# Optimization experiments

Hardware: AMD Instinct MI355X
Metric: run time of the kernel (lower is better)

## Reference

```python
"""Two layers of a hybrid autoregressive decoder trunk with parallel head groups.

Per layer (sandwich RMSNorm around every sub-layer):
  1. macaron half-step SwiGLU FFN:  h += 0.5 * post(ffn1(pre(h)))
  2. parallel token mixing: one combined input projection of pre(h), whose columns are
     partitioned among three head groups that all read the same normalised input:
       A multi-scale causal pooling mixer (4 channel groups, trailing windows 2/4/8/16)
       B forgetting attention (FoX): softmax logits + cumulative log forget-gate bias
       C MoBA block-sparse attention: top-3 past 256-blocks (by q . mean k) + own block,
         keys/values gathered; T5 relative-position bias (shared across layers)
     outputs concatenated over head groups -> one output projection -> post-norm -> residual
  3. macaron half-step SwiGLU FFN:  h += 0.5 * post(ffn2(pre(h)))
  4. per-layer input embedding: h += post(sigmoid(pre(h) @ Wg) * (p[i] @ Wp))

Inputs: x (BATCH, SEQ, D_MODEL) f32, p (DEPTH, BATCH, SEQ, 256) f32, weights.
Output: (BATCH, SEQ, D_MODEL).
"""
import math
import jax, jax.numpy as jnp
from jax import lax

D_MODEL = 2048
BATCH = 8
SEQ = 2048
DEPTH = 2

PLE_DIM = 256
HEAD_DIM = 128
POOL_WIDTH = D_MODEL // 4
POOL_WINDOWS = (2, 4, 8, 16)
POOL_GROUP = POOL_WIDTH // len(POOL_WINDOWS)
FOX_HEADS = (D_MODEL - POOL_WIDTH) // (2 * HEAD_DIM)
FOX_WIDTH = FOX_HEADS * HEAD_DIM
MOBA_HEADS = FOX_HEADS
MOBA_WIDTH = MOBA_HEADS * HEAD_DIM
MOBA_BLOCK = 256
MOBA_TOPK = 3
MOBA_QCHUNK = 16
FOX_QBLOCK = 128
REL_BUCKETS = 32
REL_MAX_EXACT = REL_BUCKETS // 2
REL_MAX_DIST = 128
D_FF = 5632
IN_WIDTH = POOL_WIDTH + 3 * FOX_WIDTH + FOX_HEADS + 3 * MOBA_WIDTH
EPS = 1e-6


def rms_norm(x, g):
    xf = x.astype(jnp.float32)
    y = xf * lax.rsqrt(jnp.mean(xf * xf, axis=-1, keepdims=True) + EPS)
    return (y * g.astype(jnp.float32)).astype(x.dtype)


def swiglu(x, w_gate, w_up, w_down):
    return (jax.nn.silu(x @ w_gate) * (x @ w_up)) @ w_down


def t5_bucket(dist):
    n = jnp.maximum(dist, 0)
    nf = jnp.maximum(n, 1).astype(jnp.float32)
    large = REL_MAX_EXACT + (jnp.log(nf / REL_MAX_EXACT) / math.log(REL_MAX_DIST / REL_MAX_EXACT)
                             * (REL_BUCKETS - REL_MAX_EXACT)).astype(jnp.int32)
    large = jnp.minimum(large, REL_BUCKETS - 1)
    return jnp.where(n < REL_MAX_EXACT, n, large)


def pool_mixer(v, pool_w, pool_scale):
    B, S, _ = v.shape
    vf = v.astype(jnp.float32)
    cs = jnp.cumsum(vf, axis=1)
    tpos = jnp.arange(S, dtype=jnp.float32)
    outs = []
    for g, w in enumerate(POOL_WINDOWS):
        lo, hi = g * POOL_GROUP, (g + 1) * POOL_GROUP
        csg = cs[..., lo:hi]
        prev = jnp.pad(csg, ((0, 0), (w, 0), (0, 0)))[:, :S]
        cnt = jnp.minimum(tpos + 1.0, float(w))[None, :, None]
        d = ((csg - prev) / cnt - vf[..., lo:hi]).astype(v.dtype)
        outs.append(d @ pool_w[g])
    return jnp.concatenate(outs, axis=-1) * pool_scale


def fox_attention(q, k, v, log_f):
    B, S, H, D = q.shape
    scale = D ** -0.5
    c = jnp.cumsum(log_f, axis=1).transpose(0, 2, 1)
    outs = []
    for i in range(S // FOX_QBLOCK):
        s0, s1 = i * FOX_QBLOCK, (i + 1) * FOX_QBLOCK
        sc = jnp.einsum('bqhd,bkhd->bhqk', q[:, s0:s1], k[:, :s1]).astype(jnp.float32) * scale
        sc = sc + c[:, :, s0:s1, None] - c[:, :, None, :s1]
        mask = jnp.arange(s0, s1)[:, None] >= jnp.arange(s1)[None, :]
        sc = jnp.where(mask, sc, -jnp.inf)
        pr = jax.nn.softmax(sc, axis=-1).astype(v.dtype)
        outs.append(jnp.einsum('bhqk,bkhd->bqhd', pr, v[:, :s1]))
    return jnp.concatenate(outs, axis=1)


def moba_attention(q, k, v, rel_bias):
    B, S, H, D = q.shape
    nb = -(-S // MOBA_BLOCK)
    s_pad = nb * MOBA_BLOCK
    pad = ((0, 0), (0, s_pad - S), (0, 0), (0, 0))
    k_pad = jnp.pad(k, pad)
    v_pad = jnp.pad(v, pad)
    k_blk = k_pad.reshape(B, nb, MOBA_BLOCK, H, D)
    k_mean = jnp.mean(k_blk.astype(jnp.float32), axis=2)
    kb = k_blk.transpose(0, 3, 1, 2, 4)
    vb = v_pad.reshape(B, nb, MOBA_BLOCK, H, D).transpose(0, 3, 1, 2, 4)
    k_sel = min(MOBA_TOPK, nb)
    scale = D ** -0.5
    b_idx = jnp.arange(B)[:, None, None, None]
    h_idx = jnp.arange(H)[None, None, :, None]
    blk_ar = jnp.arange(nb)
    in_blk = jnp.arange(MOBA_BLOCK)
    QC = MOBA_QCHUNK

    def chunk(ci):
        t0 = ci * QC
        own = t0 // MOBA_BLOCK
        qc = lax.dynamic_slice_in_dim(q, t0, QC, axis=1)
        tpos = t0 + jnp.arange(QC)
        gate = jnp.einsum('bqhd,bnhd->bqhn', qc.astype(jnp.float32), k_mean)
        gate = jnp.where(blk_ar < own, gate, -jnp.inf)
        _, idx = lax.top_k(gate, k_sel)
        valid = idx < own
        kg = kb[b_idx, h_idx, idx]
        vg = vb[b_idx, h_idx, idx]
        s_sel = jnp.einsum('bqhd,bqhnkd->bqhnk', qc, kg).astype(jnp.float32) * scale
        kpos = idx[..., None] * MOBA_BLOCK + in_blk
        dist = tpos[None, :, None, None, None] - kpos
        s_sel = s_sel + rel_bias[t5_bucket(dist), h_idx[..., None]].astype(jnp.float32)
        s_sel = jnp.where(valid[..., None], s_sel, -jnp.inf)
        k_own = lax.dynamic_slice_in_dim(k_pad, own * MOBA_BLOCK, MOBA_BLOCK, axis=1)
        v_own = lax.dynamic_slice_in_dim(v_pad, own * MOBA_BLOCK, MOBA_BLOCK, axis=1)
        s_own = jnp.einsum('bqhd,bkhd->bqhk', qc, k_own).astype(jnp.float32) * scale
        dist_own = tpos[:, None] - (own * MOBA_BLOCK + in_blk)[None, :]
        bias_own = rel_bias[t5_bucket(dist_own)].astype(jnp.float32).transpose(0, 2, 1)
        s_own = jnp.where((dist_own >= 0)[:, None, :], s_own + bias_own, -jnp.inf)
        scores = jnp.concatenate([s_sel.reshape(B, QC, H, k_sel * MOBA_BLOCK), s_own], axis=-1)
        pr = jax.nn.softmax(scores, axis=-1).astype(v.dtype)
        p_sel = pr[..., :k_sel * MOBA_BLOCK].reshape(B, QC, H, k_sel, MOBA_BLOCK)
        p_own = pr[..., k_sel * MOBA_BLOCK:]
        return (jnp.einsum('bqhnk,bqhnkd->bqhd', p_sel, vg)
                + jnp.einsum('bqhk,bkhd->bqhd', p_own, v_own))

    out = lax.map(chunk, jnp.arange(S // QC))
    return out.transpose(1, 0, 2, 3, 4).reshape(B, S, H, D)


def setup_inputs(seed: int = 0) -> dict:
    key = jax.random.key(seed)
    ks = jax.random.split(key, 32)
    f32 = jnp.float32

    def nrm(k, shape, fan_in):
        return jax.random.normal(k, shape, f32) * (fan_in ** -0.5)

    def gain(k, shape):
        return 1.0 + 0.05 * jax.random.normal(k, shape, f32)

    return {
        "x": jax.random.normal(ks[0], (BATCH, SEQ, D_MODEL), f32),
        "p": jax.random.normal(ks[1], (DEPTH, BATCH, SEQ, PLE_DIM), f32),
        "rel_bias": 0.5 * jax.random.normal(ks[2], (REL_BUCKETS, MOBA_HEADS), f32),
        "ffn1_pre_g": gain(ks[3], (DEPTH, D_MODEL)),
        "ffn1_post_g": gain(ks[4], (DEPTH, D_MODEL)),
        "ffn1_w_gate": nrm(ks[5], (DEPTH, D_MODEL, D_FF), D_MODEL),
        "ffn1_w_up": nrm(ks[6], (DEPTH, D_MODEL, D_FF), D_MODEL),
        "ffn1_w_down": nrm(ks[7], (DEPTH, D_FF, D_MODEL), D_FF),
        "mix_pre_g": gain(ks[8], (DEPTH, D_MODEL)),
        "mix_post_g": gain(ks[9], (DEPTH, D_MODEL)),
        "w_in": nrm(ks[10], (DEPTH, D_MODEL, IN_WIDTH), D_MODEL),
        "fox_forget_bias": jax.random.uniform(ks[11], (DEPTH, FOX_HEADS), f32, 1.0, 4.0),
        "pool_w": nrm(ks[12], (DEPTH, len(POOL_WINDOWS), POOL_GROUP, POOL_GROUP), POOL_GROUP),
        "pool_scale": gain(ks[13], (DEPTH, POOL_WIDTH)),
        "w_out": nrm(ks[14], (DEPTH, D_MODEL, D_MODEL), D_MODEL),
        "ffn2_pre_g": gain(ks[15], (DEPTH, D_MODEL)),
        "ffn2_post_g": gain(ks[16], (DEPTH, D_MODEL)),
        "ffn2_w_gate": nrm(ks[17], (DEPTH, D_MODEL, D_FF), D_MODEL),
        "ffn2_w_up": nrm(ks[18], (DEPTH, D_MODEL, D_FF), D_MODEL),
        "ffn2_w_down": nrm(ks[19], (DEPTH, D_FF, D_MODEL), D_FF),
        "ple_pre_g": gain(ks[20], (DEPTH, D_MODEL)),
        "ple_post_g": gain(ks[21], (DEPTH, D_MODEL)),
        "ple_w_gate": nrm(ks[22], (DEPTH, D_MODEL, D_MODEL), D_MODEL),
        "ple_w_proj": nrm(ks[23], (DEPTH, PLE_DIM, D_MODEL), PLE_DIM),
    }


def reference(x, p, rel_bias, ffn1_pre_g, ffn1_post_g, ffn1_w_gate, ffn1_w_up, ffn1_w_down,
              mix_pre_g, mix_post_g, w_in, fox_forget_bias, pool_w, pool_scale, w_out,
              ffn2_pre_g, ffn2_post_g, ffn2_w_gate, ffn2_w_up, ffn2_w_down,
              ple_pre_g, ple_post_g, ple_w_gate, ple_w_proj):
    B, S, _ = x.shape
    o_fq = POOL_WIDTH
    o_fk = o_fq + FOX_WIDTH
    o_fv = o_fk + FOX_WIDTH
    o_ff = o_fv + FOX_WIDTH
    o_mq = o_ff + FOX_HEADS
    o_mk = o_mq + MOBA_WIDTH
    o_mv = o_mk + MOBA_WIDTH
    h = x
    for i in range(DEPTH):
        f = swiglu(rms_norm(h, ffn1_pre_g[i]), ffn1_w_gate[i], ffn1_w_up[i], ffn1_w_down[i])
        h = h + 0.5 * rms_norm(f, ffn1_post_g[i])
        u = rms_norm(h, mix_pre_g[i])
        z = u @ w_in[i]
        y_pool = pool_mixer(z[..., :o_fq], pool_w[i], pool_scale[i])
        fq = z[..., o_fq:o_fk].reshape(B, S, FOX_HEADS, HEAD_DIM)
        fk = z[..., o_fk:o_fv].reshape(B, S, FOX_HEADS, HEAD_DIM)
        fv = z[..., o_fv:o_ff].reshape(B, S, FOX_HEADS, HEAD_DIM)
        log_f = jax.nn.log_sigmoid(z[..., o_ff:o_mq].astype(jnp.float32)
                                   + fox_forget_bias[i].astype(jnp.float32))
        y_fox = fox_attention(fq, fk, fv, log_f).reshape(B, S, FOX_WIDTH)
        mq = z[..., o_mq:o_mk].reshape(B, S, MOBA_HEADS, HEAD_DIM)
        mk = z[..., o_mk:o_mv].reshape(B, S, MOBA_HEADS, HEAD_DIM)
        mv = z[..., o_mv:].reshape(B, S, MOBA_HEADS, HEAD_DIM)
        y_moba = moba_attention(mq, mk, mv, rel_bias).reshape(B, S, MOBA_WIDTH)
        y = jnp.concatenate([y_pool, y_fox, y_moba], axis=-1) @ w_out[i]
        h = h + rms_norm(y, mix_post_g[i])
        f = swiglu(rms_norm(h, ffn2_pre_g[i]), ffn2_w_gate[i], ffn2_w_up[i], ffn2_w_down[i])
        h = h + 0.5 * rms_norm(f, ffn2_post_g[i])
        g = jax.nn.sigmoid(rms_norm(h, ple_pre_g[i]) @ ple_w_gate[i])
        e = p[i] @ ple_w_proj[i]
        h = h + rms_norm(g * e, ple_post_g[i])
    return h
```

## Files before the change

### kernel.hip

```cpp
#include <hip/hip_runtime.h>
#include <hip/hip_cooperative_groups.h>
#include <cstdio>
#include <cstdint>
namespace cg = cooperative_groups;
__device__ __forceinline__ int tid_launder() { int t = threadIdx.x; asm volatile("" : "+v"(t)); return t; }
#define TIDX tid_launder()
#ifndef WT_STORES
#define WT_STORES 0
#endif
typedef unsigned wt_u32x4 __attribute__((ext_vector_type(4)));
typedef unsigned wt_u32x2 __attribute__((ext_vector_type(2)));
__device__ __forceinline__ void st16(void* p, wt_u32x4 v) {
#if WT_STORES
    asm volatile("global_store_dwordx4 %0, %1, off sc1\n\ts_nop 1" :: "v"(p), "v"(v) : "memory");
#else
    *(wt_u32x4*)p = v;
#endif
}
__device__ __forceinline__ void st8(void* p, wt_u32x2 v) {
#if WT_STORES
    asm volatile("global_store_dwordx2 %0, %1, off sc1\n\ts_nop 1" :: "v"(p), "v"(v) : "memory");
#else
    *(wt_u32x2*)p = v;
#endif
}
#ifndef N_LAUNCH_MODE
#define N_LAUNCH_MODE 1
#endif
namespace pg8 {
#define PG8_LAS __attribute__((address_space(3)))
typedef unsigned short bf16_t;
typedef short bf16x8 __attribute__((ext_vector_type(8)));
typedef float f32x4 __attribute__((ext_vector_type(4)));
typedef unsigned u32x4 __attribute__((ext_vector_type(4)));
constexpr int BM = 256, BK = 64, HALF = 128, HTB = HALF * BK * 2  , STAGE_BYTES = 8 * HTB, NXCD = 8, WGM = 8;

__host__ __device__ __forceinline__ int lds_byte(int r, int c) { const int st = (r >> 4) * 2 + (c >> 5), rr = r & 15, cc = c & 31, ob = rr * 64 + cc * 2; return st * 1024 + (ob ^ (((ob >> 9) & 1) << 5)); }
__host__ __device__ __forceinline__ void stage_rc(int b, int& R, int& C) { const int st = b / 1024, sb = b % 1024, swz = sb ^ (((sb >> 9) & 1) << 5); R = (st >> 1) * 16 + swz / 64; C = (st & 1) * 32 + (swz % 64) / 2; }
__host__ __device__ __forceinline__ int perm32(int rho) { const int n = rho >> 4, i = rho & 15; return 8 * (i >> 2) + 4 * n + (i & 3); }

struct Unit { int pm, pn; };
struct Gemm { const bf16_t* A; const bf16_t* Bt; int M, N, K, ld; };

struct StaticOrder {
    int nM, nN, nwg, G, c, wgm;
    __host__ __device__ void init(int M, int N, int G_, int c_, int wgm_ = WGM) { nM = M / BM; nN = N / BM; nwg = nM * nN; G = G_; c = c_; wgm = wgm_; }
    __host__ __device__ bool next(int i, Unit& u) const {
        const long L = (long)i * G + c; if (L >= nwg) return false;
        int wgid = (int)L; { const int q = nwg / NXCD, r = nwg % NXCD, xcd = wgid % NXCD, off = wgid / NXCD; wgid = (xcd < r ? xcd * (q + 1) : r * (q + 1) + (xcd - r) * q) + off; }
        const int nig = wgm * nN, gid = wgid / nig, fm = gid * wgm, gsz = (nM - fm) < wgm ? (nM - fm) : wgm;
        u.pm = fm + ((wgid % nig) % gsz); u.pn = (wgid % nig) / gsz; return true;
    }
    __device__ __forceinline__ void a_ready(const Unit&) const {}
    __device__ __forceinline__ void done(const Unit&) const {}
};

__device__ __forceinline__ unsigned cvt_pk_bf16(float lo, float hi) { unsigned r; asm volatile("v_cvt_pk_bf16_f32 %0, %1, %2" : "=v"(r) : "v"(lo), "v"(hi)); return r; }
__device__ __forceinline__ float silu_mul(float g, float u) { const float e = __builtin_amdgcn_exp2f(-1.4426950408889634f * g); return g * u * __builtin_amdgcn_rcpf(1.0f + e); }
__device__ __forceinline__ float sigmoidf_(float g) { const float e = __builtin_amdgcn_exp2f(-1.4426950408889634f * g); return __builtin_amdgcn_rcpf(1.0f + e); }
__device__ __forceinline__ float bf_lo(unsigned v) { return __uint_as_float(v << 16); }
__device__ __forceinline__ float bf_hi(unsigned v) { return __uint_as_float(v & 0xffff0000u); }
struct EpiSwiGLU {
    static constexpr bool PERM = true, AFTER_DRAIN = false;
    bf16_t* O; int ldc; const float* r2;
    __device__ __forceinline__ void operator()(const f32x4 (&acc)[2][2][4][2], const Unit& u, int wr, int wc, int fr_, int fq_) const {
        const int t_ = TIDX, fr = t_ & 15, fq = (t_ >> 4) & 3;
        const int row0 = u.pm * BM + wr * 64 + fr, col0 = u.pn * HALF + wc * 32 + 8 * fq;
#pragma unroll
        for (int ai = 0; ai < 2; ++ai)
#pragma unroll
            for (int m = 0; m < 4; ++m) {
                bf16_t* rowp = O + (size_t)(row0 + ai * HALF + m * 16) * ldc + col0;
                const f32x4 g0 = acc[ai][0][m][0], g1 = acc[ai][0][m][1], u0 = acc[ai][1][m][0], u1 = acc[ai][1][m][1];
                u32x4 w;
                w.x = cvt_pk_bf16(silu_mul(g0[0], u0[0]), silu_mul(g0[1], u0[1])); w.y = cvt_pk_bf16(silu_mul(g0[2], u0[2]), silu_mul(g0[3], u0[3]));
                w.z = cvt_pk_bf16(silu_mul(g1[0], u1[0]), silu_mul(g1[1], u1[1])); w.w = cvt_pk_bf16(silu_mul(g1[2], u1[2]), silu_mul(g1[3], u1[3]));
                st16(rowp, w);
            }
    }
};
template <bool KSUM> struct EpiBf16P {
    static constexpr bool PERM = true, AFTER_DRAIN = false;
    bf16_t* O; int ldc; float* ksum; const float* r2;
    __device__ __forceinline__ void operator()(const f32x4 (&acc)[2][2][4][2], const Unit& u, int wr, int wc, int fr_, int fq_) const {
        const int t_ = TIDX, fr = t_ & 15, fq = (t_ >> 4) & 3;
        const int row0 = u.pm * BM + wr * 64 + fr, col0 = u.pn * BM + wc * 32 + 8 * fq;
#pragma unroll
        for (int ai = 0; ai < 2; ++ai)
#pragma unroll
            for (int m = 0; m < 4; ++m) {
                bf16_t* rowp = O + (size_t)(row0 + ai * HALF + m * 16) * ldc + col0;
#pragma unroll
                for (int bj = 0; bj < 2; ++bj) { const f32x4 v0 = acc[ai][bj][m][0], v1 = acc[ai][bj][m][1];
                    u32x4 w; w.x = cvt_pk_bf16(v0[0], v0[1]); w.y = cvt_pk_bf16(v0[2], v0[3]); w.z = cvt_pk_bf16(v1[0], v1[1]); w.w = cvt_pk_bf16(v1[2], v1[3]);
                    st16(rowp + bj * HALF, w); }
            }
        if constexpr (KSUM) {
            if (u.pn >= 14 && u.pn < 17) {
#pragma unroll
                for (int bj = 0; bj < 2; ++bj)
#pragma unroll
                    for (int n = 0; n < 2; ++n) {
                        f32x4 s = (f32x4){0.f, 0.f, 0.f, 0.f};
#pragma unroll
                        for (int ai = 0; ai < 2; ++ai)
#pragma unroll
                            for (int m = 0; m < 4; ++m) s += acc[ai][bj][m][n];
#pragma unroll
                        for (int e = 0; e < 4; ++e) { float v = s[e]; v += __shfl_xor(v, 1); v += __shfl_xor(v, 2); v += __shfl_xor(v, 4); v += __shfl_xor(v, 8); s[e] = v; }
                        if (fr == 0) *(f32x4*)(ksum + (size_t)(u.pm * 2 + wr) * 768 + (u.pn - 14) * BM + bj * HALF + wc * 32 + 8 * fq + 4 * n) = s;
                    }
            }
        }
    }
};
struct EpiBf16Mul {
    static constexpr bool PERM = true, AFTER_DRAIN = false;
    bf16_t* O; int ldc; const bf16_t* E; const float* r2;
    __device__ __forceinline__ void operator()(const f32x4 (&acc)[2][2][4][2], const Unit& u, int wr, int wc, int fr_, int fq_) const {
        const int t_ = TIDX, fr = t_ & 15, fq = (t_ >> 4) & 3;
        const int row0 = u.pm * BM + wr * 64 + fr, col0 = u.pn * BM + wc * 32 + 8 * fq;
#pragma unroll
        for (int ai = 0; ai < 2; ++ai)
#pragma unroll
            for (int m = 0; m < 4; ++m) { const size_t off = (size_t)(row0 + ai * HALF + m * 16) * ldc + col0;
#pragma unroll
                for (int bj = 0; bj < 2; ++bj) { const f32x4 v0 = acc[ai][bj][m][0], v1 = acc[ai][bj][m][1];
                    const u32x4 ev = *(const u32x4*)(E + off + bj * HALF);
                    u32x4 w;
                    w.x = cvt_pk_bf16(sigmoidf_(v0[0]) * bf_lo(ev.x), sigmoidf_(v0[1]) * bf_hi(ev.x)); w.y = cvt_pk_bf16(sigmoidf_(v0[2]) * bf_lo(ev.y), sigmoidf_(v0[3]) * bf_hi(ev.y));
                    w.z = cvt_pk_bf16(sigmoidf_(v1[0]) * bf_lo(ev.z), sigmoidf_(v1[1]) * bf_hi(ev.z)); w.w = cvt_pk_bf16(sigmoidf_(v1[2]) * bf_lo(ev.w), sigmoidf_(v1[3]) * bf_hi(ev.w));
                    st16(O + off + bj * HALF, w); } }
    }
};
template <class Epi, class Sched, bool ALIGN_EPI = false, bool SP2 = false>
__device__ __forceinline__ void gemm_phase(PG8_LAS unsigned char* lds, const Gemm g, const Sched& S, const Epi& E) {
    const int tid = TIDX, wid = __builtin_amdgcn_readfirstlane(tid >> 6), lane = tid & 63, wr = wid >> 2, wc = wid & 3, fr = lane & 15, fq = lane >> 4;
    const int K = g.K, nt = K / BK, LD = g.ld;
    unsigned voffA[2], voffB[2];
#pragma unroll
    for (int i = 0; i < 2; ++i) { int R, C; stage_rc(tid * 16 + i * 8192, R, C); const int Rb = Epi::PERM ? ((R & ~31) + perm32(R & 31)) : R;
        voffA[i] = (unsigned)(R * LD + C) * 2u; voffB[i] = (unsigned)(Rb * LD + C) * 2u; }
    const size_t kstep = (size_t)(BK * 2);
    const size_t hstep = (size_t)HALF * LD * 2;
    const size_t tstep = 2 * hstep;
    const unsigned ldsw = (unsigned)wid * 1024u;
    const int aoff = lds_byte(wr * 64 + fr, fq * 8), boff = lds_byte(wc * 32 + fr, fq * 8);
#define PG8_SA(b, h) (((b) * 2 + (h)) * HTB)
#define PG8_SB(b, h) ((4 + (b) * 2 + (h)) * HTB)
#define PG8_STAGE(bufoff, gbase, voff) do { _Pragma("unroll") for (int _i = 0; _i < 2; ++_i) \
        __builtin_amdgcn_global_load_lds((const unsigned*)((const char*)(gbase) + (voff)[_i]), (PG8_LAS unsigned*)(lds + (bufoff) + ldsw + _i * 8192), 16, 0, 0); } while (0)
#define PG8_LDA(dst, b, h) do { _Pragma("unroll") for (int m = 0; m < 4; ++m) _Pragma("unroll") for (int k = 0; k < 2; ++k) dst[m][k] = *(const PG8_LAS bf16x8*)(lds + PG8_SA(b, h) + aoff + m * 2048 + k * 1024); } while (0)
#define PG8_LDB(dst, b, h) do { _Pragma("unroll") for (int n = 0; n < 2; ++n) _Pragma("unroll") for (int k = 0; k < 2; ++k) dst[n][k] = *(const PG8_LAS bf16x8*)(lds + PG8_SB(b, h) + boff + n * 2048 + k * 1024); } while (0)
#define PG8_MMA(ai, bj, At, Bt) do { __builtin_amdgcn_s_setprio(1); _Pragma("unroll") for (int m = 0; m < 4; ++m) _Pragma("unroll") for (int n = 0; n < 2; ++n) _Pragma("unroll") for (int k = 0; k < 2; ++k) \
        acc[ai][bj][m][n] = __builtin_amdgcn_mfma_f32_16x16x32_bf16(Bt[n][k], At[m][k], acc[ai][bj][m][n], 0, 0, 0); __builtin_amdgcn_s_setprio(0); } while (0)
#define PG8_WAIT_V(n) asm volatile("s_waitcnt vmcnt(" #n ")" ::: "memory")
#define PG8_WAIT_L(n) asm volatile("s_waitcnt lgkmcnt(" #n ")" ::: "memory")
#define PG8_BAR __builtin_amdgcn_s_barrier()
#define PG8_SCHED __builtin_amdgcn_sched_barrier(0)
    Unit cur, nxt; int ui = 0;
    if (!S.next(0, cur)) return;
    f32x4 acc[2][2][4][2];
// ... 144 lines not shown
    volatile LAS unsigned* st;
};

__device__ __forceinline__ XcdBarrier xcd_barrier_post(unsigned* bar, volatile LAS unsigned* st) {
    XcdBarrier b; b.bar = bar; b.x = xb_xcc_id(); b.st = st;
    if (threadIdx.x == 0) (void)xb_add(&bar[XB_XCNT(b.x)], 1u);
    return b;
}
__device__ __forceinline__ void xcd_barrier_complete(unsigned* bar, unsigned x, unsigned& nloc, unsigned& nx) {
    const unsigned G = gridDim.x * gridDim.y * gridDim.z;
    unsigned sum, cnt, mine, sp = 0u;
    for (;;) {
        sum = 0u; cnt = 0u; mine = 0u;
#pragma unroll
        for (unsigned j = 0; j < 16; ++j) { const unsigned c = xb_ld(&bar[XB_XCNT(j)]); sum += c; cnt += (c > 0u) ? 1u : 0u; mine = (j == x) ? c : mine; }
        if (sum == G) break;
        __builtin_amdgcn_s_sleep(1);
        if ((++sp & 255u) == 0u) { if (xb_ld(&bar[XB_TMO])) break; if (sp > XB_SPIN_CAP) { atomicAdd(&bar[XB_TMO], 1u); break; } }
    }
    nloc = mine > 0u ? mine : 1u; nx = cnt > 0u ? cnt : 1u;
}

__device__ __forceinline__ void xcd_barrier(const XcdBarrier& b) {
    asm volatile("s_waitcnt vmcnt(0)" ::: "memory");
    __syncthreads();
    if (threadIdx.x == 0) {
        unsigned* bar = b.bar;
        __builtin_amdgcn_s_waitcnt(0);
        unsigned nloc = b.st[0], nx = b.st[1];
        if (nloc == 0u) { xcd_barrier_complete(bar, b.x, nloc, nx); b.st[0] = nloc; b.st[1] = nx; }
        const unsigned old = xb_add(&bar[XB_XSUB(b.x)], 1u);
        const unsigned gen = old / nloc;
        if (old + 1u == (gen + 1u) * nloc) {
            __builtin_amdgcn_fence(__ATOMIC_RELEASE, "agent");
            asm volatile("s_waitcnt vmcnt(0)" ::: "memory");
            const unsigned og = xb_add(&bar[XB_TOP], 1u);
            const unsigned tg = og / nx;
            if (og + 1u == (tg + 1u) * nx) xb_add(&bar[XB_TOPGEN], 1u);
            else XB_SPIN(xb_ld(&bar[XB_TOPGEN]) == tg, bar);
            __builtin_amdgcn_fence(__ATOMIC_ACQUIRE, "agent");
            xb_add(&bar[XB_XGEN(b.x)], 1u);
            asm volatile("s_waitcnt vmcnt(0)" ::: "memory");
        } else {
            XB_SPIN(xb_ld(&bar[XB_XGEN(b.x)]) == gen, bar);
            __builtin_amdgcn_fence(__ATOMIC_ACQUIRE, "agent");
            asm volatile("s_waitcnt vmcnt(0)" ::: "memory");
        }
    }
    __syncthreads();
}


__device__ __forceinline__ unsigned cvtpk(float lo, float hi) { unsigned r; asm volatile("v_cvt_pk_bf16_f32 %0, %1, %2" : "=v"(r) : "v"(lo), "v"(hi)); return r; }
__device__ __forceinline__ float wave_sum(float v) {
#pragma unroll
    for (int o = 1; o < 64; o <<= 1) v += __shfl_xor(v, o);
    return v;
}
__device__ __forceinline__ float bfs2f(short s) { return __uint_as_float(((unsigned)(unsigned short)s) << 16); }
#define LDS_WAIT() asm volatile("s_waitcnt lgkmcnt(0)" ::: "memory")

__device__ __forceinline__ void conv_item(const float* W, const float* gk, int ldw, int ldt, int nsrc0, bf16_t* WT, int drow0, int kb, LAS float* scr, int lane) {
    const int k0 = 64 * kb;
    const float* wp = W + (size_t)k0 * ldw + nsrc0 + lane;
    float v[64];
#pragma unroll
    for (int i = 0; i < 64; ++i) v[i] = wp[(size_t)i * ldw];
    if (gk) {
#pragma unroll
        for (int i = 0; i < 64; ++i) v[i] *= gk[k0 + i];
    }
#pragma unroll
    for (int i = 0; i < 64; ++i) scr[i * 65 + lane] = v[i];
    LDS_WAIT(); asm volatile("" ::: "memory");
    const int c = lane & 7;
#pragma unroll
    for (int j = 0; j < 8; ++j) { const int n = (lane >> 3) + 8 * j; const LAS float* s = scr + (8 * c) * 65 + n;
        u32x4 o; o.x = cvtpk(s[0 * 65], s[1 * 65]); o.y = cvtpk(s[2 * 65], s[3 * 65]); o.z = cvtpk(s[4 * 65], s[5 * 65]); o.w = cvtpk(s[6 * 65], s[7 * 65]);
        *(u32x4*)(WT + (size_t)(drow0 + n) * ldt + k0 + 8 * c) = o; }
    LDS_WAIT(); asm volatile("" ::: "memory");
}
__device__ __forceinline__ bool conv_seg(int& it, const float* W, const float* gk, int K, int ldw, int nbeg, int ngrp, bf16_t* WT, int ldt, int mode, int row_off, LAS float* scr, int lane) {
    const int items = (K / 64) * ngrp;
    if (it >= items) { it -= items; return false; }
    const int kb = it / ngrp, nb = it % ngrp, nloc = 64 * nb;
    const int dst = (mode == 0) ? (row_off + nloc) : ((nloc >> 7) * 256 + (nloc & 127) + (mode == 2 ? 128 : 0));
    conv_item(W, gk, ldw, ldt, nbeg + nloc, WT, dst, kb, scr, lane);
    return true;
}
__device__ __forceinline__ void convert_layer(ArgsP a, LAS unsigned char* lds, int L) {
    const int tid = TIDX, lane = tid & 63, wave = __builtin_amdgcn_readfirstlane(tid >> 6);
    LAS float* scr = (LAS float*)(lds + wave * 16640);
    const int gw = blockIdx.x * 8 + wave, NGW = gridDim.x * 8;
    unsigned char* ws = a->ws;
    const size_t oFF = (size_t)L * DM * DFF, oDD = (size_t)L * DM * DM;
    constexpr int I_FF = (DM / 64) * (DFF / 64);
    constexpr int NITEMS = 6 * I_FF + 32 * 44 + 32 * 36 + 2 * (32 * 32) + 4 * 32 + 16;
    for (int it0 = gw; it0 < NITEMS; it0 += NGW) {
        int it = it0;
        if (conv_seg(it, a->in[5] + oFF, a->in[3] + (size_t)L * DM, DM, DFF, 0, DFF / 64, (bf16_t*)(ws + WS_W1A), LDU, 1, 0, scr, lane)) continue;
        if (conv_seg(it, a->in[6] + oFF, a->in[3] + (size_t)L * DM, DM, DFF, 0, DFF / 64, (bf16_t*)(ws + WS_W1A), LDU, 2, 0, scr, lane)) continue;
        if (conv_seg(it, a->in[7] + oFF, nullptr, DFF, DM, 0, DM / 64, (bf16_t*)(ws + WS_W2A), LDACT, 0, 0, scr, lane)) continue;
        if (conv_seg(it, a->in[10] + (size_t)L * DM * INW, a->in[8] + (size_t)L * DM, DM, INW, 0, 44, (bf16_t*)(ws + WS_WIN), LDU, 0, 0, scr, lane)) continue;
        if (conv_seg(it, a->in[10] + (size_t)L * DM * INW, a->in[8] + (size_t)L * DM, DM, INW, 2822, 36, (bf16_t*)(ws + WS_WIN), LDU, 0, 2816, scr, lane)) continue;
        if (conv_seg(it, a->in[14] + oDD, nullptr, DM, DM, 0, DM / 64, (bf16_t*)(ws + WS_WO), LDY, 0, 0, scr, lane)) continue;
        if (conv_seg(it, a->in[17] + oFF, a->in[15] + (size_t)L * DM, DM, DFF, 0, DFF / 64, (bf16_t*)(ws + WS_W1B), LDU, 1, 0, scr, lane)) continue;
        if (conv_seg(it, a->in[18] + oFF, a->in[15] + (size_t)L * DM, DM, DFF, 0, DFF / 64, (bf16_t*)(ws + WS_W1B), LDU, 2, 0, scr, lane)) continue;
        if (conv_seg(it, a->in[19] + oFF, nullptr, DFF, DM, 0, DM / 64, (bf16_t*)(ws + WS_W2B), LDACT, 0, 0, scr, lane)) continue;
        if (conv_seg(it, a->in[22] + oDD, a->in[20] + (size_t)L * DM, DM, DM, 0, DM / 64, (bf16_t*)(ws + WS_WG), LDU, 0, 0, scr, lane)) continue;
        if (conv_seg(it, a->in[23] + (size_t)L * PLE * DM, nullptr, PLE, DM, 0, DM / 64, (bf16_t*)(ws + WS_WP), PLE, 0, 0, scr, lane)) continue;
        { const int g = it >> 2; int r = it & 3; conv_seg(r, a->in[12] + (size_t)(L * 4 + g) * 16384, nullptr, 128, 128, 0, 2, (bf16_t*)(ws + WS_PW) + (size_t)g * 16384, 128, 0, 0, scr, lane); }
// ... 130 lines not shown
    const int nk = 256 * (qt + 1);
    if (!moba) {
        f32x4 v = (f32x4){0.f, 0.f, 0.f, 0.f};
        if (4 * tid < nk) v = *(const f32x4*)(logf + (size_t)(b * NH + h) * SEQ + 4 * tid);
        v.y += v.x; v.z += v.y; v.w += v.z;
        const float tot = v.w; float inc = tot;
#pragma unroll
        for (int o = 1; o < 64; o <<= 1) { const float t = __shfl_up(inc, o); if (lane >= o) inc += t; }
        if (lane == 63) red[wave] = inc;
        __syncthreads();
        float base = inc - tot;
#pragma unroll
        for (int w = 0; w < 8; ++w) if (w < wave) base += red[w];
        v = (v + base) * LOG2E;
        if (4 * tid < nk) *(LAS f32x4*)(cbuf + 4 * tid) = v;
    } else {
        for (int idx = tid; idx < 1024; idx += 512) { const int j = idx >> 7, d = idx & 127; const float* p0 = ksum + (size_t)((b * 8 + j) * 2) * 768 + h * HD + d; kmb[idx] = (p0[0] + p0[768]) * (1.f / 256.f); }
        if (tid <= 128) { const int n = tid; int bk;
            if (n < 16) bk = n; else { const float nf = (float)n; bk = 16 + (int)(__builtin_amdgcn_logf(nf * 0.0625f) * (16.f / 3.f)); bk = bk < 31 ? bk : 31; }
            lut[n] = rel_bias[bk * NH + h] * LOG2E; }
    }
    __syncthreads();
    unsigned sel = 0u; float cq2 = 0.f;
    if (moba) {
        float g[7];
#pragma unroll
        for (int j = 0; j < 7; ++j) { g[j] = -INFINITY;
            if (j < qt) { float s = 0.f;
#pragma unroll
                for (int kk = 0; kk < 8; ++kk) { const LAS float* kp = kmb + j * 128 + 16 * kk + 8 * hh; const f32x4 k0 = *(const LAS f32x4*)kp, k1 = *(const LAS f32x4*)(kp + 4); const bf16x8 q = qf[kk];
                    s += bfs2f(q[0]) * k0.x + bfs2f(q[1]) * k0.y + bfs2f(q[2]) * k0.z + bfs2f(q[3]) * k0.w + bfs2f(q[4]) * k1.x + bfs2f(q[5]) * k1.y + bfs2f(q[6]) * k1.z + bfs2f(q[7]) * k1.w; }
                s += __shfl_xor(s, 32); g[j] = s; } }
#pragma unroll
        for (int j = 0; j < 7; ++j) { int cnt = 0;
#pragma unroll
            for (int i = 0; i < 7; ++i) if (i != j) cnt += ((g[i] > g[j]) || (g[i] == g[j] && i < j)) ? 1 : 0;
            if (j < qt && cnt < 3) sel |= 1u << j; }
    } else cq2 = cbuf[qrow];

    const float sc2 = 0.08838834764831845f * LOG2E;
    f32x16 o0 = zero16(), o1 = zero16(), o2 = zero16(), o3 = zero16();
    float mrun = -INFINITY, lsum = 0.f;
    const int ntiles = 4 * (qt + 1);
    const int qmin_w = 256 * qt + 32 * wave, qmax_w = qmin_w + 31;
    const int r0 = tid >> 4, ch0 = tid & 15;
    const bf16_t* kg = Z + ((size_t)b * SEQ + r0) * ZW + kcol + 8 * ch0;
    u32x4 pk0 = *(const u32x4*)kg, pk1 = *(const u32x4*)(kg + (size_t)32 * ZW), pv0 = *(const u32x4*)(kg + 768), pv1 = *(const u32x4*)(kg + (size_t)32 * ZW + 768);
    const int kwoff = r0 * KSTR + ch0 * 16, vwoff = L_V + r0 * VSTR + ch0 * 16;
    const int kroff = ql * KSTR + 16 * hh;
    const int vroff = L_V + (4 * hh + ((lane & 15) >> 2)) * VSTR + (16 * ((lane >> 4) & 1) + 4 * (lane & 3)) * 2;
    *(LAS u32x4*)(lds + kwoff) = pk0; *(LAS u32x4*)(lds + kwoff + 32 * KSTR) = pk1;
    *(LAS u32x4*)(lds + vwoff) = pv0; *(LAS u32x4*)(lds + vwoff + 32 * VSTR) = pv1;
    kg += (size_t)64 * ZW; pk0 = *(const u32x4*)kg; pk1 = *(const u32x4*)(kg + (size_t)32 * ZW); pv0 = *(const u32x4*)(kg + 768); pv1 = *(const u32x4*)(kg + (size_t)32 * ZW + 768);
    kg += (size_t)64 * ZW;
    u32x4 qk0 = *(const u32x4*)kg, qk1 = *(const u32x4*)(kg + (size_t)32 * ZW), qv0 = *(const u32x4*)(kg + 768), qv1 = *(const u32x4*)(kg + (size_t)32 * ZW + 768);
    asm volatile("s_waitcnt lgkmcnt(0)" ::: "memory"); __builtin_amdgcn_s_barrier(); asm volatile("" ::: "memory");
    for (int t = 0; t < ntiles; ++t) {
        const int cur = (t & 1) * BUFB, nxt = BUFB - cur;
        if (t + 1 < ntiles) {
            *(LAS u32x4*)(lds + nxt + kwoff) = pk0; *(LAS u32x4*)(lds + nxt + kwoff + 32 * KSTR) = pk1;
            *(LAS u32x4*)(lds + nxt + vwoff) = pv0; *(LAS u32x4*)(lds + nxt + vwoff + 32 * VSTR) = pv1;
            pk0 = qk0; pk1 = qk1; pv0 = qv0; pv1 = qv1;
            if (t + 3 < ntiles) { kg += (size_t)64 * ZW; qk0 = *(const u32x4*)kg; qk1 = *(const u32x4*)(kg + (size_t)32 * ZW); qv0 = *(const u32x4*)(kg + 768); qv1 = *(const u32x4*)(kg + (size_t)32 * ZW + 768); }
        }
        const LAS unsigned char* Kb = lds + cur; const LAS unsigned char* Vb = lds + cur;
        const int k0 = 64 * t;
        if (k0 <= qmax_w) {
            f32x16 s0 = zero16(), s1 = zero16();
#pragma unroll
            for (int kk = 0; kk < 8; ++kk) { const bf16x8 a0 = *(const LAS bf16x8*)(Kb + kroff + 32 * kk), a1 = *(const LAS bf16x8*)(Kb + kroff + 32 * KSTR + 32 * kk);
                s0 = mfma32(a0, qf[kk], s0); s1 = mfma32(a1, qf[kk], s1); }
            if (!moba) {
#pragma unroll
                for (int ig = 0; ig < 4; ++ig) { const f32x4 cb0 = *(const LAS f32x4*)(cbuf + k0 + 8 * ig + 4 * hh), cb1 = *(const LAS f32x4*)(cbuf + k0 + 32 + 8 * ig + 4 * hh);
#pragma unroll
                    for (int e = 0; e < 4; ++e) { s0[4 * ig + e] = __builtin_fmaf(s0[4 * ig + e], sc2, cq2 - cb0[e]); s1[4 * ig + e] = __builtin_fmaf(s1[4 * ig + e], sc2, cq2 - cb1[e]); } }
                if (k0 + 63 > qmin_w) {
#pragma unroll
                    for (int i = 0; i < 16; ++i) { const int key = k0 + (i & 3) + 8 * (i >> 2) + 4 * hh; if (key > qrow) s0[i] = -INFINITY; if (key + 32 > qrow) s1[i] = -INFINITY; }
                }
            } else {
                const bool past = k0 < 256 * qt;
                if (past && (k0 + 63 + 113 <= qmin_w)) {
                    const float bias = ((sel >> (k0 >> 8)) & 1u) ? lut[128] : -INFINITY;
#pragma unroll
                    for (int i = 0; i < 16; ++i) { s0[i] = __builtin_fmaf(s0[i], sc2, bias); s1[i] = __builtin_fmaf(s1[i], sc2, bias); }
                } else {
#pragma unroll
                    for (int i = 0; i < 16; ++i) { const int key = k0 + (i & 3) + 8 * (i >> 2) + 4 * hh; const int d0 = qrow - key, d1 = d0 - 32;
                        const int dd0 = d0 < 0 ? 0 : (d0 > 128 ? 128 : d0), dd1 = d1 < 0 ? 0 : (d1 > 128 ? 128 : d1);
                        float v0 = __builtin_fmaf(s0[i], sc2, lut[dd0]), v1 = __builtin_fmaf(s1[i], sc2, lut[dd1]);
                        s0[i] = d0 < 0 ? -INFINITY : v0; s1[i] = d1 < 0 ? -INFINITY : v1; }
                }
                if (past && !(k0 + 63 + 113 <= qmin_w) && !((sel >> (k0 >> 8)) & 1u)) {
#pragma unroll
                    for (int i = 0; i < 16; ++i) { s0[i] = -INFINITY; s1[i] = -INFINITY; }
                }
            }
            float tm = fmaxf(s0[0], s1[0]);
#pragma unroll
            for (int i = 1; i < 16; ++i) tm = fmaxf(tm, fmaxf(s0[i], s1[i]));
            tm = fmaxf(tm, __shfl_xor(tm, 32));
            const float mnew = fmaxf(mrun, tm);
            const float muse = (mnew == -INFINITY) ? 0.f : mnew;
            const float alpha = __builtin_amdgcn_exp2f(mrun - muse);
            mrun = mnew;
            float ps = 0.f;
#pragma unroll
            for (int i = 0; i < 16; ++i) { s0[i] = __builtin_amdgcn_exp2f(s0[i] - muse); s1[i] = __builtin_amdgcn_exp2f(s1[i] - muse); ps += s0[i] + s1[i]; }
            lsum = lsum * alpha + ps;
            o0 *= alpha; o1 *= alpha; o2 *= alpha; o3 *= alpha;
            bf16x8 pb[4];
            { u32x4 w;
              w.x = cvtpk(s0[0], s0[1]); w.y = cvtpk(s0[2], s0[3]); w.z = cvtpk(s0[4], s0[5]); w.w = cvtpk(s0[6], s0[7]); pb[0] = __builtin_bit_cast(bf16x8, w);
              w.x = cvtpk(s0[8], s0[9]); w.y = cvtpk(s0[10], s0[11]); w.z = cvtpk(s0[12], s0[13]); w.w = cvtpk(s0[14], s0[15]); pb[1] = __builtin_bit_cast(bf16x8, w);
              w.x = cvtpk(s1[0], s1[1]); w.y = cvtpk(s1[2], s1[3]); w.z = cvtpk(s1[4], s1[5]); w.w = cvtpk(s1[6], s1[7]); pb[2] = __builtin_bit_cast(bf16x8, w);
              w.x = cvtpk(s1[8], s1[9]); w.y = cvtpk(s1[10], s1[11]); w.z = cvtpk(s1[12], s1[13]); w.w = cvtpk(s1[14], s1[15]); pb[3] = __builtin_bit_cast(bf16x8, w); }
#pragma unroll
            for (int c = 0; c < 4; ++c) {
                const LAS unsigned char* vp = Vb + vroff + (16 * c) * VSTR;
#define ATT_PV(db, od) { const s16x4 lo = vtr(vp + 64 * (db)), hi = vtr(vp + 8 * VSTR + 64 * (db)); const bf16x8 A = __builtin_shufflevector(lo, hi, 0, 1, 2, 3, 4, 5, 6, 7); od = mfma32(A, pb[c], od); }
                ATT_PV(0, o0) ATT_PV(1, o1) ATT_PV(2, o2) ATT_PV(3, o3)
#undef ATT_PV
            }
        }
        asm volatile("s_waitcnt lgkmcnt(0)" ::: "memory"); __builtin_amdgcn_s_barrier(); asm volatile("" ::: "memory");
    }
    lsum += __shfl_xor(lsum, 32);
    const float inv = 1.f / lsum;
    bf16_t* yp = Y + tok * LDY + (moba ? 1280 : 512) + h * HD + 4 * hh;
#define ATT_ST(db, od) { _Pragma("unroll") for (int ig = 0; ig < 4; ++ig) { u32x2 w; w.x = cvtpk(od[4 * ig] * inv, od[4 * ig + 1] * inv); w.y = cvtpk(od[4 * ig + 2] * inv, od[4 * ig + 3] * inv); st8(yp + 32 * (db) + 8 * ig, w); } }
    ATT_ST(0, o0) ATT_ST(1, o1) ATT_ST(2, o2) ATT_ST(3, o3)
#undef ATT_ST
}

__device__ __forceinline__ void pool_item(LAS unsigned char* lds, const bf16_t* Z, bf16_t* Y, const bf16_t* PW, const float* pscale, const int tile, const int g) {
    const int tid = TIDX, lane = tid & 63, wave = __builtin_amdgcn_readfirstlane(tid >> 6), ql = lane & 31, hh = lane >> 5;
    const int tok0 = tile * 256;
    constexpr int VST = 69632;
    __syncthreads();
    const bool first = (tok0 & 2047) == 0;
    {
        u32x4 sv[9];
#pragma unroll
        for (int i = 0; i < 9; ++i) { const int c = tid + 512 * i, row = c >> 4, ch = c & 15;
            sv[i] = (u32x4){0u, 0u, 0u, 0u};
            if (c < 271 * 16 && !(first && row < 15)) sv[i] = *(const u32x4*)(Z + (size_t)(tok0 - 15 + row) * ZW + g * 128 + 8 * ch); }
#pragma unroll
        for (int i = 0; i < 9; ++i) { const int c = tid + 512 * i, row = c >> 4, ch = c & 15;
            if (c < 271 * 16) *(LAS u32x4*)(lds + VST + row * 272 + 16 * ch) = sv[i]; }
    }
    __syncthreads();
    { const int cp = tid & 63, seg = tid >> 6;
#define POOL_ROWS(W) \
      for (int i = 0; i < 32; ++i) { const int row = 32 * seg + i, pos = (tok0 + row) & 2047; \
        const int cnt = (pos + 1 < (W)) ? pos + 1 : (W); \
        const LAS unsigned char* vp = lds + VST + (row + 15) * 272 + 4 * cp; \
        float s0 = 0.f, s1 = 0.f; \
        _Pragma("unroll") for (int sft = (W) - 1; sft >= 0; --sft) { const unsigned v = *(const LAS unsigned*)(vp - sft * 272); if (sft < cnt) { s0 += pg8::bf_lo(v); s1 += pg8::bf_hi(v); } } \
        const unsigned vc = *(const LAS unsigned*)vp; \
        const float fc = (float)cnt; \
        *(LAS unsigned*)(lds + row * 272 + 4 * cp) = cvtpk(s0 / fc - pg8::bf_lo(vc), s1 / fc - pg8::bf_hi(vc)); }
      if (g == 0) { POOL_ROWS(2) } else if (g == 1) { POOL_ROWS(4) } else if (g == 2) { POOL_ROWS(8) } else { POOL_ROWS(16) }
#undef POOL_ROWS
    }
    __syncthreads();
    bf16x8 bfr[8];
#pragma unroll
    for (int kk = 0; kk < 8; ++kk) bfr[kk] = *(const LAS bf16x8*)(lds + (32 * wave + ql) * 272 + 32 * kk + 16 * hh);
    const size_t tok = (size_t)tok0 + 32 * wave + ql;
    bf16x8 wa[4][8];
#pragma unroll
    for (int nb = 0; nb < 4; ++nb) { const bf16_t* wp = PW + (size_t)g * 16384 + (32 * nb + ql) * 128 + 8 * hh;
#pragma unroll
        for (int kk = 0; kk < 8; ++kk) wa[nb][kk] = *(const bf16x8*)(wp + 16 * kk); }
#pragma unroll
    for (int nb = 0; nb < 4; ++nb) {
        f32x16 acc = zero16();
#pragma unroll
        for (int kk = 0; kk < 8; ++kk) acc = mfma32(wa[nb][kk], bfr[kk], acc);
#pragma unroll
        for (int ig = 0; ig < 4; ++ig) { const f32x4 sc = *(const f32x4*)(pscale + g * 128 + 32 * nb + 8 * ig + 4 * hh);
            u32x2 o; o.x = cvtpk(acc[4 * ig] * sc.x, acc[4 * ig + 1] * sc.y); o.y = cvtpk(acc[4 * ig + 2] * sc.z, acc[4 * ig + 3] * sc.w);
            st8(Y + tok * LDY + g * 128 + 32 * nb + 8 * ig + 4 * hh, o); }
    }
}
}

__device__ __forceinline__ void attn_phase(ArgsP a, LAS unsigned char* lds, int L) {
    const bf16_t* Z = (const bf16_t*)(a->ws + WS_R); bf16_t* Y = (bf16_t*)(a->ws + WS_Y);
    const float* logf = (const float*)(a->ws + WS_LOGF); const float* ksum = (const float*)(a->ws + WS_KSUM);
    const int blk = blockIdx.x, G = gridDim.x;
    const int nrounds = (G == 256) ? 3 : (768 + G - 1) / G;
    for (int r = 0; r < nrounds; ++r) {
        const int e = (G == 256) ? ((r == 0) ? blk : (r == 1 ? 511 - blk : 512 + (blk ^ 1))) : (blk + r * G);
        if (e >= 768) break;
        const int qt = 7 - e / 96, rest = e % 96, moba = rest & 1, bh = rest >> 1;
        att::attn_item(lds, Z, Y, logf, ksum, a->in[2], moba, bh / 6, bh % 6, qt);
    }
    for (int pi = blk; pi < 256; pi += G) att::pool_item(lds, Z, Y, (const bf16_t*)(a->ws + WS_PW), a->in[13] + (size_t)L * 512, pi >> 2, pi & 3);
}

#ifndef WGM_N2048
#define WGM_N2048 4
#endif
template <class Epi> __device__ __forceinline__ void run_gemm(LAS unsigned char* lds, const bf16_t* A, const bf16_t* Bt, int N, int K, int ld, const Epi& E) {
    pg8::Gemm g{A, Bt, T_, N, K, ld}; pg8::StaticOrder S; S.init(T_, N, (int)gridDim.x, (int)blockIdx.x, (N == DM) ? WGM_N2048 : 8);
    pg8::gemm_phase<Epi, pg8::StaticOrder, true, true>(lds, g, S, E);
}

__device__ __forceinline__ void run_phase(ArgsP a, LAS unsigned char* lds, const int ph) {
    const int L = ph / NPH_LAYER, k = ph % NPH_LAYER;
    unsigned char* ws = a->ws;
    bf16_t* U = (bf16_t*)(ws + WS_U); bf16_t* Y = (bf16_t*)(ws + WS_Y); bf16_t* R = (bf16_t*)(ws + WS_R); bf16_t* E = (bf16_t*)(ws + WS_E);
    bf16_t* F = (bf16_t*)(ws + WS_F);
    const size_t oG = (size_t)L * DM;
#ifndef PHSEL
#define PHSEL 0xFFFF
#endif
    if ((PHSEL & 1) && k == 0) {
        convert_layer(a, lds, L);
        if (L == 0) { __syncthreads(); rowwise(a, lds, a->in[0], nullptr, 0.f, nullptr, nullptr, false, nullptr, nullptr, false); }
    } else if ((PHSEL & 2) && (k == 1 || k == 8)) {
        pg8::EpiSwiGLU Ep{R, LDACT, (const float*)(ws + WS_R2)};
        run_gemm(lds, U, (const bf16_t*)(ws + (k == 1 ? WS_W1A : WS_W1B)), 2 * DFF, DM, LDU, Ep);
    } else if ((PHSEL & 4) && (k == 2 || k == 6 || k == 9 || k == 10)) {
        pg8::EpiBf16P<false> Ep{(k == 10) ? E : F, DM, nullptr, nullptr};
        const bf16_t* A = (k == 6) ? Y : ((k == 10) ? (const bf16_t*)(ws + WS_PBF) : R);
        const bf16_t* Bt = (const bf16_t*)(ws + (k == 2 ? WS_W2A : (k == 6 ? WS_WO : (k == 9 ? WS_W2B : WS_WP))));
        run_gemm(lds, A, Bt, DM, (k == 6) ? DM : ((k == 10) ? PLE : DFF), (k == 6) ? LDY : ((k == 10) ? PLE : LDACT), Ep);
    } else if ((PHSEL & 8) && k == 4) {
        pg8::EpiBf16P<true> Ep{R, ZW, (float*)(ws + WS_KSUM), (const float*)(ws + WS_R2)};
        run_gemm(lds, U, (const bf16_t*)(ws + WS_WIN), ZW, DM, LDU, Ep);
// ... 63 lines not shown
```

Baseline: 5.885 ms.

## Use DPP reductions, shorten attention K/V prefetch depth, stream pool weights

Replaces shuffle-based row and wave reductions with DPP-based reductions. The attention loop's K/V global prefetch goes from two tiles ahead to one, and the explicit waitcnt+barrier becomes __syncthreads. The pool mixer now loads weight fragments per output block instead of preloading all 32 up front. Together these cut register pressure and cross-lane traffic, at the cost of less latency hiding for global loads in the attention and pool paths.

```diff
diff --git a/kernel.hip b/kernel.hip
--- a/kernel.hip
+++ b/kernel.hip
@@ -5,6 +5,18 @@
 namespace cg = cooperative_groups;
 __device__ __forceinline__ int tid_launder() { int t = threadIdx.x; asm volatile("" : "+v"(t)); return t; }
 #define TIDX tid_launder()
+#define DPP_F(old, v, ctrl, row_mask, bc) __builtin_bit_cast(float, __builtin_amdgcn_update_dpp(__builtin_bit_cast(int, (float)(old)), __builtin_bit_cast(int, (float)(v)), (ctrl), (row_mask), 0xF, (bc)))
+__device__ __forceinline__ float row_sum16(float v) {
+    v += DPP_F(0.f, v, 0xB1, 0xF, true);
+    v += DPP_F(0.f, v, 0x4E, 0xF, true);
+    v += DPP_F(0.f, v, 0x141, 0xF, true);
+    v += DPP_F(0.f, v, 0x140, 0xF, true);
+    return v; }
+__device__ __forceinline__ float wave_sum_dpp(float v) {
+    v = row_sum16(v);
+    v += DPP_F(0.f, v, 0x142, 0xA, false);
+    v += DPP_F(0.f, v, 0x143, 0xC, false);
+    return __builtin_bit_cast(float, __builtin_amdgcn_readlane(__builtin_bit_cast(int, v), 63)); }
 #ifndef WT_STORES
 #define WT_STORES 0
 #endif
@@ -107,7 +119,7 @@
 #pragma unroll
                             for (int m = 0; m < 4; ++m) s += acc[ai][bj][m][n];
 #pragma unroll
-                        for (int e = 0; e < 4; ++e) { float v = s[e]; v += __shfl_xor(v, 1); v += __shfl_xor(v, 2); v += __shfl_xor(v, 4); v += __shfl_xor(v, 8); s[e] = v; }
+                        for (int e = 0; e < 4; ++e) s[e] = row_sum16(s[e]);
                         if (fr == 0) *(f32x4*)(ksum + (size_t)(u.pm * 2 + wr) * 768 + (u.pn - 14) * BM + bj * HALF + wc * 32 + 8 * fq + 4 * n) = s;
                     }
             }
@@ -358,11 +370,7 @@
 
 
 __device__ __forceinline__ unsigned cvtpk(float lo, float hi) { unsigned r; asm volatile("v_cvt_pk_bf16_f32 %0, %1, %2" : "=v"(r) : "v"(lo), "v"(hi)); return r; }
-__device__ __forceinline__ float wave_sum(float v) {
-#pragma unroll
-    for (int o = 1; o < 64; o <<= 1) v += __shfl_xor(v, o);
-    return v;
-}
+__device__ __forceinline__ float wave_sum(float v) { return wave_sum_dpp(v); }
 __device__ __forceinline__ float bfs2f(short s) { return __uint_as_float(((unsigned)(unsigned short)s) << 16); }
 #define LDS_WAIT() asm volatile("s_waitcnt lgkmcnt(0)" ::: "memory")
 
@@ -599,16 +607,13 @@
     *(LAS u32x4*)(lds + kwoff) = pk0; *(LAS u32x4*)(lds + kwoff + 32 * KSTR) = pk1;
     *(LAS u32x4*)(lds + vwoff) = pv0; *(LAS u32x4*)(lds + vwoff + 32 * VSTR) = pv1;
     kg += (size_t)64 * ZW; pk0 = *(const u32x4*)kg; pk1 = *(const u32x4*)(kg + (size_t)32 * ZW); pv0 = *(const u32x4*)(kg + 768); pv1 = *(const u32x4*)(kg + (size_t)32 * ZW + 768);
-    kg += (size_t)64 * ZW;
-    u32x4 qk0 = *(const u32x4*)kg, qk1 = *(const u32x4*)(kg + (size_t)32 * ZW), qv0 = *(const u32x4*)(kg + 768), qv1 = *(const u32x4*)(kg + (size_t)32 * ZW + 768);
-    asm volatile("s_waitcnt lgkmcnt(0)" ::: "memory"); __builtin_amdgcn_s_barrier(); asm volatile("" ::: "memory");
+    __syncthreads();
     for (int t = 0; t < ntiles; ++t) {
         const int cur = (t & 1) * BUFB, nxt = BUFB - cur;
         if (t + 1 < ntiles) {
             *(LAS u32x4*)(lds + nxt + kwoff) = pk0; *(LAS u32x4*)(lds + nxt + kwoff + 32 * KSTR) = pk1;
             *(LAS u32x4*)(lds + nxt + vwoff) = pv0; *(LAS u32x4*)(lds + nxt + vwoff + 32 * VSTR) = pv1;
-            pk0 = qk0; pk1 = qk1; pv0 = qv0; pv1 = qv1;
-            if (t + 3 < ntiles) { kg += (size_t)64 * ZW; qk0 = *(const u32x4*)kg; qk1 = *(const u32x4*)(kg + (size_t)32 * ZW); qv0 = *(const u32x4*)(kg + 768); qv1 = *(const u32x4*)(kg + (size_t)32 * ZW + 768); }
+            if (t + 2 < ntiles) { kg += (size_t)64 * ZW; pk0 = *(const u32x4*)kg; pk1 = *(const u32x4*)(kg + (size_t)32 * ZW); pv0 = *(const u32x4*)(kg + 768); pv1 = *(const u32x4*)(kg + (size_t)32 * ZW + 768); }
         }
         const LAS unsigned char* Kb = lds + cur; const LAS unsigned char* Vb = lds + cur;
         const int k0 = 64 * t;
@@ -671,7 +676,7 @@
 #undef ATT_PV
             }
         }
-        asm volatile("s_waitcnt lgkmcnt(0)" ::: "memory"); __builtin_amdgcn_s_barrier(); asm volatile("" ::: "memory");
+        __syncthreads();
     }
     lsum += __shfl_xor(lsum, 32);
     const float inv = 1.f / lsum;
@@ -716,16 +721,12 @@
 #pragma unroll
     for (int kk = 0; kk < 8; ++kk) bfr[kk] = *(const LAS bf16x8*)(lds + (32 * wave + ql) * 272 + 32 * kk + 16 * hh);
     const size_t tok = (size_t)tok0 + 32 * wave + ql;
-    bf16x8 wa[4][8];
-#pragma unroll
-    for (int nb = 0; nb < 4; ++nb) { const bf16_t* wp = PW + (size_t)g * 16384 + (32 * nb + ql) * 128 + 8 * hh;
-#pragma unroll
-        for (int kk = 0; kk < 8; ++kk) wa[nb][kk] = *(const bf16x8*)(wp + 16 * kk); }
 #pragma unroll
     for (int nb = 0; nb < 4; ++nb) {
         f32x16 acc = zero16();
-#pragma unroll
-        for (int kk = 0; kk < 8; ++kk) acc = mfma32(wa[nb][kk], bfr[kk], acc);
+        const bf16_t* wp = PW + (size_t)g * 16384 + (32 * nb + ql) * 128 + 8 * hh;
+#pragma unroll
+        for (int kk = 0; kk < 8; ++kk) { const bf16x8 A = *(const bf16x8*)(wp + 16 * kk); acc = mfma32(A, bfr[kk], acc); }
 #pragma unroll
         for (int ig = 0; ig < 4; ++ig) { const f32x4 sc = *(const f32x4*)(pscale + g * 128 + 32 * nb + 8 * ig + 4 * hh);
             u32x2 o; o.x = cvtpk(acc[4 * ig] * sc.x, acc[4 * ig + 1] * sc.y); o.y = cvtpk(acc[4 * ig + 2] * sc.z, acc[4 * ig + 3] * sc.w);
```

Measured after the change: 5.779 ms. Within noise of the previous version (-1.8%).
